# Performance work log

Measured on AMD Instinct MI355X. Metric: run time of the kernel, lower is better.

## Reference

```python
"""One layer of a hybrid decoder trunk: Hymba-style parallel head groups (GLA + sliding-window GQA with sinks)
wrapped in a Conformer-style macaron pair of half-step SwiGLU FFNs, with Gemma-2 sandwich RMSNorm and 16 prepended
learned meta tokens.

Inputs:  x (BATCH, SEQ, D_MODEL) float32 plus per-layer parameters (stacked over DEPTH).
Output:  (BATCH, SEQ, D_MODEL); meta-token positions are dropped.
"""
import jax, jax.numpy as jnp
from jax import lax
import numpy as np

D_MODEL = 1024
BATCH = 2
SEQ = 8192
DEPTH = 1

N_META = 16
D_MIX = D_MODEL
GLA_WIDTH = D_MIX // 2
GLA_HEADS = 4
GLA_DV = GLA_WIDTH // GLA_HEADS
GLA_DK = GLA_DV // 2
GLA_KEY_WIDTH = GLA_HEADS * GLA_DK
GLA_GATE_RANK = 16
GLA_TAU = 16.0
GLA_CHUNK = 64
SWA_WIDTH = D_MIX - GLA_WIDTH
SWA_HEAD_DIM = 64
SWA_Q_HEADS = SWA_WIDTH // SWA_HEAD_DIM
SWA_KV_HEADS = 2
SWA_GROUP = SWA_Q_HEADS // SWA_KV_HEADS
SWA_KV_WIDTH = SWA_KV_HEADS * SWA_HEAD_DIM
WINDOW = 128
SWA_BLOCK = 128
ROPE_THETA = 10000.0
D_FF = 256 * ((8 * D_MODEL // 3 + 255) // 256)
NORM_EPS = 1e-6
NEG_INF = -1e30

IN_SPLITS = (GLA_KEY_WIDTH, GLA_KEY_WIDTH, GLA_WIDTH, GLA_WIDTH, GLA_GATE_RANK,
             SWA_WIDTH, SWA_KV_WIDTH, SWA_KV_WIDTH)
D_IN = sum(IN_SPLITS)


def rms_norm(x, w):
    xf = x.astype(jnp.float32)
    y = xf * lax.rsqrt(jnp.mean(xf * xf, axis=-1, keepdims=True) + NORM_EPS)
    return (y * w.astype(jnp.float32)).astype(x.dtype)


def swiglu(x, w_gate, w_up, w_down):
    return (jax.nn.silu(x @ w_gate) * (x @ w_up)) @ w_down


def rope(x, pos):
    hd = x.shape[-1]
    inv_freq = 1.0 / (ROPE_THETA ** (jnp.arange(0, hd, 2, dtype=jnp.float32) / hd))
    ang = pos.astype(jnp.float32)[:, None] * inv_freq[None, :]
    ang = jnp.concatenate([ang, ang], axis=-1)[:, None, :]
    xf = x.astype(jnp.float32)
    x1, x2 = jnp.split(xf, 2, axis=-1)
    rot = jnp.concatenate([-x2, x1], axis=-1)
    return (xf * jnp.cos(ang) + rot * jnp.sin(ang)).astype(x.dtype)


def gla_chunked(q, k, v, log_a):
    """Gated linear attention S_t = diag(a_t) S_{t-1} + k_t^T v_t, o_t = q_t S_t, in chunks of GLA_CHUNK.
    q, k, log_a: (B, L, H, dk); v: (B, L, H, dv). Sequence is front-padded so that the leading
    (meta) positions form their own partial chunk. Returns (B, L, H, dv)."""
    B, L, H, dk = q.shape
    dv = v.shape[-1]
    C = GLA_CHUNK
    pad = (-L) % C
    n = (L + pad) // C

    def to_chunks(t):
        t = jnp.pad(t, ((0, 0), (pad, 0), (0, 0), (0, 0)))
        return t.reshape(B, n, C, H, t.shape[-1]).transpose(1, 0, 3, 2, 4).astype(jnp.float32)

    qc = to_chunks(q) * (dk ** -0.5)
    kc = to_chunks(k)
    vc = to_chunks(v)
    bc = jnp.cumsum(to_chunks(log_a), axis=3)
    causal = jnp.tril(jnp.ones((C, C), dtype=bool))[None, None, :, :, None]

    def step(S, inp):
        qi, ki, vi, bi = inp
        diff = bi[:, :, :, None, :] - bi[:, :, None, :, :]
        decay = jnp.exp(jnp.where(causal, diff, -jnp.inf))
        attn = jnp.einsum('bhid,bhjd,bhijd->bhij', qi, ki, decay)
        o = jnp.einsum('bhij,bhjv->bhiv', attn, vi) + \
            jnp.einsum('bhid,bhdv->bhiv', qi * jnp.exp(bi), S)
        b_last = bi[:, :, -1:, :]
        S = jnp.exp(b_last[:, :, 0, :])[..., None] * S + \
            jnp.einsum('bhjd,bhjv->bhdv', ki * jnp.exp(b_last - bi), vi)
        return S, o

    S0 = jnp.zeros((B, H, dk, dv), jnp.float32)
    _, o = lax.scan(step, S0, (qc, kc, vc, bc))
    o = o.transpose(1, 0, 3, 2, 4).reshape(B, n * C, H, dv)[:, pad:]
    return o.astype(v.dtype)


def swa_with_sinks(q, k, v, sinks):
    """Causal sliding-window GQA (window WINDOW) in banded blocks, meta-token keys always visible,
    per-head learned sink logit in the softmax denominator.
    q (B, L, HQ, hd), k/v (B, L, HKV, hd), sinks (HQ,). Returns (B, L, HQ, hd)."""
    B, L, HQ, hd = q.shape
    T = SWA_BLOCK
    KV, G = SWA_KV_HEADS, SWA_GROUP
    pad = (-L) % T
    Lp = L + pad
    nb = Lp // T
    qb = jnp.pad(q, ((0, 0), (pad, 0), (0, 0), (0, 0))).reshape(B, nb, T, KV, G, hd)
    kp = jnp.pad(k, ((0, 0), (pad + T, 0), (0, 0), (0, 0))).reshape(B, nb + 1, T, KV, hd)
    vp = jnp.pad(v, ((0, 0), (pad + T, 0), (0, 0), (0, 0))).reshape(B, nb + 1, T, KV, hd)
    k_band = jnp.concatenate([kp[:, :-1], kp[:, 1:]], axis=2)
    v_band = jnp.concatenate([vp[:, :-1], vp[:, 1:]], axis=2)
    k_meta = k[:, :N_META]
    v_meta = v[:, :N_META]

    qpos = (jnp.arange(Lp) - pad).reshape(nb, T)
    kpos_all = (jnp.arange(Lp + T) - pad - T).reshape(nb + 1, T)
    kpos = jnp.concatenate([kpos_all[:-1], kpos_all[1:]], axis=1)
    dq = qpos[:, :, None]
    dk_ = kpos[:, None, :]
    band_mask = (dk_ >= N_META) & (dk_ <= dq) & (dq - dk_ < WINDOW)
    meta_mask = jnp.arange(N_META)[None, None, :] <= dq
    mask = jnp.concatenate([band_mask, meta_mask], axis=-1)

    scale = hd ** -0.5
    s_band = jnp.einsum('bntkgd,bnskd->bnkgts', qb, k_band).astype(jnp.float32)
    s_meta = jnp.einsum('bntkgd,bmkd->bnkgtm', qb, k_meta).astype(jnp.float32)
    s = jnp.concatenate([s_band, s_meta], axis=-1) * scale
    s = jnp.where(mask[None, :, None, None], s, NEG_INF)
    sink = sinks.astype(jnp.float32).reshape(KV, G)[None, None, :, :, None, None]
    m = jnp.maximum(jnp.max(s, axis=-1, keepdims=True), sink)
    p = jnp.exp(s - m)
    p = p / (jnp.sum(p, axis=-1, keepdims=True) + jnp.exp(sink - m))
    p = p.astype(v.dtype)
    o = jnp.einsum('bnkgts,bnskd->bntkgd', p[..., :2 * T], v_band) + \
        jnp.einsum('bnkgtm,bmkd->bntkgd', p[..., 2 * T:], v_meta)
    return o.reshape(B, Lp, HQ, hd)[:, pad:]


def hybrid_mixer(h, w_in, gla_w_a2, gla_b_a, gla_out_norm, swa_sinks, swa_out_norm, w_out):
    """Parallel head groups over the same normalised input h (B, L, D_MODEL)."""
    B, L, _ = h.shape
    pos = jnp.arange(L, dtype=jnp.int32)
    proj = h @ w_in
    offsets = [int(o) for o in np.cumsum(IN_SPLITS)[:-1]]
    gq, gk, gv, gg, ga, sq, sk, sv = jnp.split(proj, offsets, axis=-1)

    log_a = jax.nn.log_sigmoid((ga @ gla_w_a2 + gla_b_a).astype(jnp.float32)) / GLA_TAU
    o_gla = gla_chunked(gq.reshape(B, L, GLA_HEADS, GLA_DK),
                        gk.reshape(B, L, GLA_HEADS, GLA_DK),
                        gv.reshape(B, L, GLA_HEADS, GLA_DV),
                        log_a.reshape(B, L, GLA_HEADS, GLA_DK))
    o_gla = rms_norm(o_gla, gla_out_norm) * jax.nn.silu(gg.reshape(B, L, GLA_HEADS, GLA_DV))
    o_gla = o_gla.reshape(B, L, GLA_WIDTH)

    q = rope(sq.reshape(B, L, SWA_Q_HEADS, SWA_HEAD_DIM), pos)
    k = rope(sk.reshape(B, L, SWA_KV_HEADS, SWA_HEAD_DIM), pos)
    v = sv.reshape(B, L, SWA_KV_HEADS, SWA_HEAD_DIM)
    o_swa = swa_with_sinks(q, k, v, swa_sinks).reshape(B, L, SWA_WIDTH)
    o_swa = rms_norm(o_swa, swa_out_norm)

    return jnp.concatenate([o_gla, o_swa], axis=-1) @ w_out


def setup_inputs(seed: int = 0) -> dict:
    key = jax.random.key(seed)
    ks = jax.random.split(key, 24)
    f32 = jnp.float32
    nrm = lambda k, shape, s: jax.random.normal(k, shape, f32) * s
    gain = lambda k, shape: 1.0 + 0.05 * jax.random.normal(k, shape, f32)
    Dp = DEPTH
    return {
        "x": jax.random.normal(ks[0], (BATCH, SEQ, D_MODEL), f32),
        "meta_tokens": nrm(ks[1], (N_META, D_MODEL), 1.0),
        "ffn1_pre_norm": gain(ks[2], (Dp, D_MODEL)),
        "ffn1_w_gate": nrm(ks[3], (Dp, D_MODEL, D_FF), D_MODEL ** -0.5),
        "ffn1_w_up": nrm(ks[4], (Dp, D_MODEL, D_FF), D_MODEL ** -0.5),
        "ffn1_w_down": nrm(ks[5], (Dp, D_FF, D_MODEL), D_FF ** -0.5),
        "ffn1_post_norm": gain(ks[6], (Dp, D_MODEL)),
        "mix_pre_norm": gain(ks[7], (Dp, D_MODEL)),
        "w_in": nrm(ks[8], (Dp, D_MODEL, D_IN), D_MODEL ** -0.5),
        "gla_w_a2": nrm(ks[9], (Dp, GLA_GATE_RANK, GLA_KEY_WIDTH), GLA_GATE_RANK ** -0.5),
        "gla_b_a": nrm(ks[10], (Dp, GLA_KEY_WIDTH), 0.1),
        "gla_out_norm": gain(ks[11], (Dp, GLA_DV)),
        "swa_sinks": nrm(ks[12], (Dp, SWA_Q_HEADS), 0.5),
        "swa_out_norm": gain(ks[13], (Dp, SWA_WIDTH)),
        "w_out": nrm(ks[14], (Dp, D_MIX, D_MODEL), D_MIX ** -0.5),
        "mix_post_norm": gain(ks[15], (Dp, D_MODEL)),
        "ffn2_pre_norm": gain(ks[16], (Dp, D_MODEL)),
        "ffn2_w_gate": nrm(ks[17], (Dp, D_MODEL, D_FF), D_MODEL ** -0.5),
        "ffn2_w_up": nrm(ks[18], (Dp, D_MODEL, D_FF), D_MODEL ** -0.5),
        "ffn2_w_down": nrm(ks[19], (Dp, D_FF, D_MODEL), D_FF ** -0.5),
        "ffn2_post_norm": gain(ks[20], (Dp, D_MODEL)),
    }


def reference(x, meta_tokens, ffn1_pre_norm, ffn1_w_gate, ffn1_w_up, ffn1_w_down, ffn1_post_norm,
              mix_pre_norm, w_in, gla_w_a2, gla_b_a, gla_out_norm, swa_sinks, swa_out_norm, w_out,
              mix_post_norm, ffn2_pre_norm, ffn2_w_gate, ffn2_w_up, ffn2_w_down, ffn2_post_norm):
    B = x.shape[0]
    meta = jnp.broadcast_to(meta_tokens.astype(x.dtype)[None], (B, N_META, x.shape[-1]))
    h = jnp.concatenate([meta, x], axis=1)
    for l in range(DEPTH):
        f = swiglu(rms_norm(h, ffn1_pre_norm[l]), ffn1_w_gate[l], ffn1_w_up[l], ffn1_w_down[l])
        h = h + 0.5 * rms_norm(f, ffn1_post_norm[l])
        m = hybrid_mixer(rms_norm(h, mix_pre_norm[l]), w_in[l], gla_w_a2[l], gla_b_a[l],
                         gla_out_norm[l], swa_sinks[l], swa_out_norm[l], w_out[l])
        h = h + rms_norm(m, mix_post_norm[l])
        f = swiglu(rms_norm(h, ffn2_pre_norm[l]), ffn2_w_gate[l], ffn2_w_up[l], ffn2_w_down[l])
        h = h + 0.5 * rms_norm(f, ffn2_post_norm[l])
    return h[:, N_META:]
```

## Files before the change

### kernel.hip

```cpp
#include <hip/hip_runtime.h>
#include <hip/hip_cooperative_groups.h>
#include <cstdio>
#include <cstdint>
#include <cmath>
namespace pg8 {
#define PG8_LAS __attribute__((address_space(3)))
typedef unsigned short bf16_t;
typedef short bf16x8 __attribute__((ext_vector_type(8)));
typedef float f32x4 __attribute__((ext_vector_type(4)));
typedef unsigned u32x4 __attribute__((ext_vector_type(4)));
constexpr int BM = 256, BK = 64, HALF = 128, HTB = HALF * BK * 2  , STAGE_BYTES = 8 * HTB, NXCD = 8, WGM = 8;

__host__ __device__ __forceinline__ int lds_byte(int r, int c) { const int st = (r >> 4) * 2 + (c >> 5), rr = r & 15, cc = c & 31, ob = rr * 64 + cc * 2; return st * 1024 + (ob ^ (((ob >> 9) & 1) << 5)); }
__host__ __device__ __forceinline__ void stage_rc(int b, int& R, int& C) { const int st = b / 1024, sb = b % 1024, swz = sb ^ (((sb >> 9) & 1) << 5); R = (st >> 1) * 16 + swz / 64; C = (st & 1) * 32 + (swz % 64) / 2; }
__host__ __device__ __forceinline__ int perm32(int rho) { const int n = rho >> 4, i = rho & 15; return 8 * (i >> 2) + 4 * n + (i & 3); }

struct Unit { int pm, pn; };
struct Gemm { const bf16_t* A; const bf16_t* Bt; int M, N, K; };

struct StaticOrder {
    int nM, nN, nwg, G, c;
    __host__ __device__ void init(int M, int N, int G_, int c_) { nM = M / BM; nN = N / BM; nwg = nM * nN; G = G_; c = c_; }
    __host__ __device__ bool next(int i, Unit& u) const {
        const long L = (long)i * G + c; if (L >= nwg) return false;
// ... 202 lines not shown
#undef PG8_LDA
#undef PG8_LDB
#undef PG8_MMA
#undef PG8_WAIT_V
#undef PG8_WAIT_L
#undef PG8_BAR
#undef PG8_SCHED
}
}

namespace cg = cooperative_groups;
typedef unsigned short bf16;
typedef float f32x4 __attribute__((ext_vector_type(4)));
typedef short bf16x8 __attribute__((ext_vector_type(8)));
typedef short s16x4 __attribute__((ext_vector_type(4)));
typedef unsigned u32x2 __attribute__((ext_vector_type(2)));
typedef unsigned u32x4 __attribute__((ext_vector_type(4)));

constexpr int D = 1024, FF = 2816, SEQ = 8192, NX = 16384, NMETA = 16, NR = NX + NMETA, NRP = 16640;
constexpr int NGU = 2 * FF, NPROJ = 2560;
constexpr float EPS = 1e-6f;
constexpr int NTHREADS = 512, NWAVES = 8;
constexpr int LDS_BYTES = 147456;

constexpr size_t SZ_WGU = (size_t)NGU * D * 2, SZ_WD = (size_t)D * FF * 2, SZ_WIN = (size_t)NPROJ * D * 2, SZ_WOUT = (size_t)D * D * 2;
constexpr size_t WS_WGU1 = 0, WS_WD1 = WS_WGU1 + SZ_WGU, WS_WIN = WS_WD1 + SZ_WD, WS_WOUT = WS_WIN + SZ_WIN, WS_WGU2 = WS_WOUT + SZ_WOUT, WS_WD2 = WS_WGU2 + SZ_WGU;
constexpr size_t WS_ROPE = WS_WD2 + SZ_WD, SZ_ROPE = (size_t)(SEQ + NMETA) * 64 * 4;
constexpr size_t WS_DL = WS_ROPE + SZ_ROPE, SZ_DL = (size_t)8 * 128 * 64 * 4;
constexpr size_t WS_A = WS_DL + SZ_DL, SZ_A = (size_t)NRP * D * 2;
constexpr size_t WS_F = WS_A + SZ_A, SZ_F = SZ_A;
constexpr size_t WS_ST = WS_F + SZ_F, SZ_ST = (size_t)8 * 128 * 8192 * 2;
constexpr size_t WS_ACT = WS_ST + SZ_ST, SZ_ACT = (size_t)NRP * FF * 2;
constexpr size_t WS_CTL = WS_ACT + SZ_ACT, SZ_CTL = 16384;
constexpr size_t WS_END = WS_CTL + SZ_CTL;
static_assert(WS_END <= (size_t)256 * 1024 * 1024, "ws map");
static_assert((size_t)8 * 128 * 8192 * 4 <= SZ_F, "UT fits in F");
constexpr size_t PO_GQ = 0, PO_GK = PO_GQ + (size_t)NRP * 256 * 2, PO_GV = PO_GK + (size_t)NRP * 256 * 2, PO_GG = PO_GV + (size_t)NRP * 512 * 2,
                 PO_SQ = PO_GG + (size_t)NRP * 512 * 2, PO_SK = PO_SQ + (size_t)NRP * 512 * 2, PO_SV = PO_SK + (size_t)NRP * 128 * 2, PO_GA = PO_SV + (size_t)NRP * 128 * 2,
                 PO_END = PO_GA + (size_t)NRP * 16 * 4;
static_assert(PO_END <= SZ_ACT, "projection outputs fit in ACT");

struct Params {
    const float *x, *meta, *n1pre, *wg1, *wu1, *wd1, *n1post, *nmixpre, *win, *wa2, *ba, *glanorm, *sinks, *swanorm, *wout, *nmixpost, *n2pre, *wg2, *wu2, *wd2, *n2post;
    float* out; unsigned char* ws;
};

__device__ __forceinline__ unsigned f2bf(float f) { unsigned u = __builtin_bit_cast(unsigned, f); return (u + 0x7fffu + ((u >> 16) & 1u)) >> 16; }
__device__ __forceinline__ unsigned pk2(float lo, float hi) { return f2bf(lo) | (f2bf(hi) << 16); }
__device__ __forceinline__ float bf2f(unsigned short b) { return __builtin_bit_cast(float, (unsigned)b << 16); }
__device__ __forceinline__ float wave_sum(float v) {
#pragma unroll
    for (int o = 1; o < 64; o <<= 1) v += __shfl_xor(v, o);
    return v;
}
__device__ __forceinline__ f32x4 mma16(bf16x8 first, bf16x8 second, f32x4 c) { return __builtin_amdgcn_mfma_f32_16x16x32_bf16(first, second, c, 0, 0, 0); }

__device__ __forceinline__ void transpose_item(const float* W, int Nsrc, int K, int srccol, int nvalid, bf16* WT, int destrow0, int kb, float* scr, int lane) {
    const int k0 = 64 * kb, c = lane & 31;
#pragma unroll 8
    for (int i = 0; i < 32; ++i) { const int kk = 2 * i + (lane >> 5); scr[kk * 33 + c] = (c < nvalid) ? W[(size_t)(k0 + kk) * Nsrc + srccol + c] : 0.f; }
    asm volatile("s_waitcnt lgkmcnt(0)" ::: "memory");
    const int c8 = lane & 7;
#pragma unroll
    for (int j = 0; j < 4; ++j) { const int n = (lane >> 3) + 8 * j; const float* s = scr + (8 * c8) * 33 + n;
        u32x4 o; o.x = pk2(s[0 * 33], s[1 * 33]); o.y = pk2(s[2 * 33], s[3 * 33]); o.z = pk2(s[4 * 33], s[5 * 33]); o.w = pk2(s[6 * 33], s[7 * 33]);
        *(u32x4*)(WT + (size_t)(destrow0 + n) * K + k0 + 8 * c8) = o; }
    asm volatile("s_waitcnt lgkmcnt(0)" ::: "memory");
}
__device__ __forceinline__ void rms_row_to_bf16(const float* xrow, const float* w, bf16* orow, int lane) {
    f32x4 v[4]; float s = 0.f;
#pragma unroll
    for (int j = 0; j < 4; ++j) { v[j] = *(const f32x4*)(xrow + 4 * lane + 256 * j); s += (v[j].x * v[j].x + v[j].y * v[j].y) + (v[j].z * v[j].z + v[j].w * v[j].w); }
    const float r = 1.f / sqrtf(wave_sum(s) * (1.f / D) + EPS);
#pragma unroll
    for (int j = 0; j < 4; ++j) { const f32x4 ww = *(const f32x4*)(w + 4 * lane + 256 * j); const f32x4 o = v[j] * r * ww;
        u32x2 p; p.x = pk2(o.x, o.y); p.y = pk2(o.z, o.w); *(u32x2*)(orow + 4 * lane + 256 * j) = p; }
}
__device__ __forceinline__ void p0_prologue(const Params& P, unsigned char* sm, int gw, int NGW, int wave, int lane) {
    unsigned char* ws = P.ws;
    float* scr = (float*)(sm + wave * 16384);
    constexpr int I_GU = 16 * 176, I_D = 44 * 32, I_IN = 16 * 80, I_OUT = 16 * 32;
    constexpr int NITEMS = 2 * I_GU + 2 * I_D + I_IN + I_OUT;
    for (int it = gw; it < NITEMS; it += NGW) {
        int r = it;
        if (r < 2 * I_GU) {
            const int which = r / I_GU; r -= which * I_GU; const int kb = r / 176, gi = r % 176, pn = gi >> 3, sub = gi & 7;
            const float* W = which == 0 ? ((sub >> 2) ? P.wu1 : P.wg1) : ((sub >> 2) ? P.wu2 : P.wg2);
// ... 42 lines not shown
            s2 += (h[j].x * h[j].x + h[j].y * h[j].y) + (h[j].z * h[j].z + h[j].w * h[j].w); }
        if (Hdst && row < NX) {
#pragma unroll
            for (int j = 0; j < 4; ++j) *(f32x4*)(Hdst + (size_t)row * D + 4 * lane + 256 * j) = h[j];
        }
        if (HAS_NEXT) {
            const float r2 = 1.f / sqrtf(wave_sum(s2) * (1.f / D) + EPS);
#pragma unroll
            for (int j = 0; j < 4; ++j) { const f32x4 w = *(const f32x4*)(wnext + 4 * lane + 256 * j); const f32x4 o = h[j] * r2 * w;
                u32x2 p; p.x = pk2(o.x, o.y); p.y = pk2(o.z, o.w); *(u32x2*)(Adst + (size_t)row * D + 4 * lane + 256 * j) = p; }
        }
    }
}

__device__ __forceinline__ void meta_down(const bf16* ACT, const bf16* Wd_t, bf16* F, unsigned char* sm, int wave, int lane) {
    const int g = blockIdx.x; if (g >= 64) return;
    const int fr = lane & 15, fq = lane >> 4;
    f32x4 acc = (f32x4){0.f, 0.f, 0.f, 0.f};
    const bf16* ap = ACT + (size_t)(NX + fr) * FF + wave * 352 + 8 * fq;
    const bf16* bp = Wd_t + (size_t)(16 * g + fr) * FF + wave * 352 + 8 * fq;
#pragma unroll
    for (int s = 0; s < 11; ++s) { const bf16x8 a = *(const bf16x8*)(ap + 32 * s), b = *(const bf16x8*)(bp + 32 * s); acc = mma16(b, a, acc); }
    f32x4* red = (f32x4*)sm;
    red[wave * 64 + lane] = acc;
    __syncthreads();
    if (wave == 0) { f32x4 t = red[lane];
#pragma unroll
        for (int w = 1; w < 8; ++w) t = t + red[w * 64 + lane];
        u32x2 p; p.x = pk2(t.x, t.y); p.y = pk2(t.z, t.w); *(u32x2*)(F + (size_t)(NX + fr) * D + 16 * g + 4 * fq) = p; }
    __syncthreads();
}

__device__ __forceinline__ int gla_row(int b, int c, int t) { return c == 0 ? (t < 48 ? -1 : NX + t - 48) : b * SEQ + (c - 1) * 64 + t; }
constexpr int GL_L = 0, GL_TOT = 16384, GL_GAS = 18432, GL_WA = 22528, GL_BIAS = 26624, GL_QS = 26880, GL_KS = 36096, GL_PS = 45312, GL_VT = 54528, GL_SS = 72960;
__device__ __forceinline__ void gla_cumlog(const Params& P, const float* GA, unsigned char* sm, int b, int h, int c, int tid) {
    float* L = (float*)(sm + GL_L); float* TOT = (float*)(sm + GL_TOT); float* GAS = (float*)(sm + GL_GAS); float* WA = (float*)(sm + GL_WA); float* BIAS = (float*)(sm + GL_BIAS);
    for (int idx = tid; idx < 1024; idx += NTHREADS) { const int t = idx >> 4, r = idx & 15; const int row = gla_row(b, c, t); GAS[idx] = row >= 0 ? GA[(size_t)row * 16 + r] : 0.f; }
    for (int idx = tid; idx < 1024; idx += NTHREADS) { const int r = idx >> 6, d = idx & 63; WA[idx] = P.wa2[r * 256 + h * 64 + d]; }
    if (tid < 64) BIAS[tid] = P.ba[h * 64 + tid];
    __syncthreads();
    for (int idx = tid; idx < 4096; idx += NTHREADS) { const int t = idx >> 6, d = idx & 63; float z = BIAS[d];
#pragma unroll
        for (int r = 0; r < 16; ++r) z += GAS[t * 16 + r] * WA[r * 64 + d];
        const float la = -(fmaxf(-z, 0.f) + log1pf(expf(-fabsf(z)))) * (1.f / 16.f);
        L[idx] = (gla_row(b, c, t) >= 0) ? la : 0.f; }
    __syncthreads();
    { const int seg = tid >> 6, d = tid & 63; float run = 0.f;
#pragma unroll
      for (int i = 0; i < 8; ++i) { run += L[(8 * seg + i) * 64 + d]; L[(8 * seg + i) * 64 + d] = run; }
      TOT[seg * 64 + d] = run; }
    __syncthreads();
    { const int seg = tid >> 6, d = tid & 63; float off = 0.f;
      for (int s = 0; s < seg; ++s) off += TOT[s * 64 + d];
#pragma unroll
      for (int i = 0; i < 8; ++i) L[(8 * seg + i) * 64 + d] += off; }
    __syncthreads();
}
__device__ __forceinline__ void gla_phase_a(const Params& P, unsigned char* sm, int tid, int wave, int lane) {
    unsigned char* ws = P.ws;
    const bf16* GK = (const bf16*)(ws + WS_ACT + PO_GK); const bf16* GV = (const bf16*)(ws + WS_ACT + PO_GV); const float* GA = (const float*)(ws + WS_ACT + PO_GA);
    float* UT = (float*)(ws + WS_F); float* DL = (float*)(ws + WS_DL);
    float* L = (float*)(sm + GL_L); bf16* KT = (bf16*)(sm + GL_KS); bf16* VT = (bf16*)(sm + GL_VT);
    const int fr = lane & 15, fq = lane >> 4;
    for (int item = blockIdx.x; item < 1024; item += gridDim.x) {
        const int bh = item >> 7, c = item & 127, b = bh >> 2, h = bh & 3;
        gla_cumlog(P, GA, sm, b, h, c, tid);
        for (int idx = tid; idx < 4096; idx += NTHREADS) { const int j = idx >> 6, d = idx & 63; const int row = gla_row(b, c, j);
            const float kv = row >= 0 ? bf2f(GK[(size_t)row * 256 + h * 64 + d]) : 0.f;
            KT[d * 72 + j] = (bf16)f2bf(kv * expf(L[63 * 64 + d] - L[j * 64 + d])); }
        for (int idx = tid; idx < 8192; idx += NTHREADS) { const int j = idx >> 7, v = idx & 127; const int row = gla_row(b, c, j);
            VT[v * 72 + j] = row >= 0 ? GV[(size_t)row * 512 + h * 128 + v] : (bf16)0; }
        __syncthreads();
        f32x4 acc[4];
#pragma unroll
        for (int dt = 0; dt < 4; ++dt) acc[dt] = (f32x4){0.f, 0.f, 0.f, 0.f};
#pragma unroll
        for (int s = 0; s < 2; ++s) { const bf16x8 vf = *(const bf16x8*)(VT + (16 * wave + fr) * 72 + 32 * s + 8 * fq);
#pragma unroll
            for (int dt = 0; dt < 4; ++dt) { const bf16x8 kf = *(const bf16x8*)(KT + (16 * dt + fr) * 72 + 32 * s + 8 * fq); acc[dt] = mma16(kf, vf, acc[dt]); } }
        float* up = UT + (size_t)item * 8192 + (16 * wave + fr) * 64 + 4 * fq;
#pragma unroll
        for (int dt = 0; dt < 4; ++dt) *(f32x4*)(up + 16 * dt) = acc[dt];
        if (tid < 64) DL[item * 64 + tid] = expf(L[63 * 64 + tid]);
        __syncthreads();
    }
}
__device__ __forceinline__ void gla_phase_b(const Params& P, int tid) {
    unsigned char* ws = P.ws;
    const float* UT = (const float*)(ws + WS_F); const float* DL = (const float*)(ws + WS_DL); bf16* ST = (bf16*)(ws + WS_ST);
    if (tid >= 256) return;
    for (int e = blockIdx.x * 256 + tid; e < 65536; e += gridDim.x * 256) {
        const int bh = e >> 13, idx = e & 8191, d = idx & 63; float S = 0.f;
        for (int c0 = 0; c0 < 128; c0 += 16) { float u[16], dl[16];
#pragma unroll
            for (int k = 0; k < 16; ++k) { u[k] = UT[(size_t)(bh * 128 + c0 + k) * 8192 + idx]; dl[k] = DL[(bh * 128 + c0 + k) * 64 + d]; }
#pragma unroll
            for (int k = 0; k < 16; ++k) { S = dl[k] * S + u[k]; ST[(size_t)(bh * 128 + c0 + k) * 8192 + idx] = (bf16)f2bf(S); } }
    }
}
__device__ __forceinline__ void gla_phase_c(const Params& P, unsigned char* sm, int tid, int wave, int lane) {
    unsigned char* ws = P.ws;
    const bf16* GQ = (const bf16*)(ws + WS_ACT + PO_GQ); const bf16* GK = (const bf16*)(ws + WS_ACT + PO_GK); const bf16* GV = (const bf16*)(ws + WS_ACT + PO_GV);
    const bf16* GG = (const bf16*)(ws + WS_ACT + PO_GG); const float* GA = (const float*)(ws + WS_ACT + PO_GA);
    const bf16* ST = (const bf16*)(ws + WS_ST); bf16* MIX = (bf16*)(ws + WS_A);
    float* L = (float*)(sm + GL_L); bf16* QS = (bf16*)(sm + GL_QS); bf16* KS = (bf16*)(sm + GL_KS); bf16* PS = (bf16*)(sm + GL_PS); bf16* VT = (bf16*)(sm + GL_VT); float* SS = (float*)(sm + GL_SS);
    const int fr = lane & 15, fq = lane >> 4;
    for (int item = blockIdx.x; item < 1024; item += gridDim.x) {
        const int bh = item >> 7, xc = item & 127, b = bh >> 2, h = bh & 3; const int rowb = b * SEQ + xc * 64;
        gla_cumlog(P, GA, sm, b, h, xc + 1, tid);
        for (int idx = tid; idx < 4096; idx += NTHREADS) { const int i = idx >> 6, d = idx & 63; const float bb = L[idx];
            QS[i * 72 + d] = (bf16)f2bf(bf2f(GQ[(size_t)(rowb + i) * 256 + h * 64 + d]) * expf(bb) * 0.125f);
            KS[i * 72 + d] = (bf16)f2bf(bf2f(GK[(size_t)(rowb + i) * 256 + h * 64 + d]) * expf(-bb)); }
        for (int idx = tid; idx < 8192; idx += NTHREADS) { const int j = idx >> 7, v = idx & 127; VT[v * 72 + j] = GV[(size_t)(rowb + j) * 512 + h * 128 + v]; }
        __syncthreads();
#pragma unroll
        for (int tt2 = 0; tt2 < 2; ++tt2) { const int tt = wave + 8 * tt2, it = tt >> 2, jt = tt & 3; f32x4 a = (f32x4){0.f, 0.f, 0.f, 0.f};
            if (jt <= it) {
#pragma unroll
                for (int s = 0; s < 2; ++s) { const bf16x8 kf = *(const bf16x8*)(KS + (16 * jt + fr) * 72 + 32 * s + 8 * fq), qf = *(const bf16x8*)(QS + (16 * it + fr) * 72 + 32 * s + 8 * fq); a = mma16(kf, qf, a); }
                if (jt == it) {
#pragma unroll
                    for (int e = 0; e < 4; ++e) if (4 * fq + e > fr) a[e] = 0.f;
                }
            }
            u32x2 p; p.x = pk2(a[0], a[1]); p.y = pk2(a[2], a[3]); *(u32x2*)(PS + (16 * it + fr) * 72 + 16 * jt + 4 * fq) = p; }
        __syncthreads();
        f32x4 acc[4];
#pragma unroll
        for (int it = 0; it < 4; ++it) acc[it] = (f32x4){0.f, 0.f, 0.f, 0.f};
        const bf16* stp = ST + (size_t)item * 8192 + (16 * wave + fr) * 64 + 8 * fq;
#pragma unroll
        for (int s = 0; s < 2; ++s) { const bf16x8 vf = *(const bf16x8*)(VT + (16 * wave + fr) * 72 + 32 * s + 8 * fq); const bf16x8 sf = *(const bf16x8*)(stp + 32 * s);
#pragma unroll
            for (int it = 0; it < 4; ++it) { const bf16x8 pf = *(const bf16x8*)(PS + (16 * it + fr) * 72 + 32 * s + 8 * fq), qf = *(const bf16x8*)(QS + (16 * it + fr) * 72 + 32 * s + 8 * fq);
                acc[it] = mma16(vf, pf, acc[it]); acc[it] = mma16(sf, qf, acc[it]); } }
#pragma unroll
        for (int it = 0; it < 4; ++it) { float p = (acc[it][0] * acc[it][0] + acc[it][1] * acc[it][1]) + (acc[it][2] * acc[it][2] + acc[it][3] * acc[it][3]);
            p += __shfl_xor(p, 16); p += __shfl_xor(p, 32); if (fq == 0) SS[wave * 64 + 16 * it + fr] = p; }
        __syncthreads();
        const f32x4 gw4 = *(const f32x4*)(P.glanorm + 16 * wave + 4 * fq);
#pragma unroll
        for (int it = 0; it < 4; ++it) { const int i = 16 * it + fr; float tot = 0.f;
#pragma unroll
            for (int w = 0; w < 8; ++w) tot += SS[w * 64 + i];
            const float r = 1.f / sqrtf(tot * (1.f / 128.f) + EPS);
            const u32x2 gb = *(const u32x2*)(GG + (size_t)(rowb + i) * 512 + h * 128 + 16 * wave + 4 * fq);
            const f32x4 gg = (f32x4){bf2f((unsigned short)(gb.x & 0xffffu)), bf2f((unsigned short)(gb.x >> 16)), bf2f((unsigned short)(gb.y & 0xffffu)), bf2f((unsigned short)(gb.y >> 16))};
            const f32x4 o = acc[it] * r * gw4 * gg;
            u32x2 p; p.x = pk2(o.x, o.y); p.y = pk2(o.z, o.w); *(u32x2*)(MIX + (size_t)(rowb + i) * D + h * 128 + 16 * wave + 4 * fq) = p; }
        __syncthreads();
    }
}

constexpr int SW_KS = 0, SW_KROW = 72, SW_VT = 2 * 208 * 72 * 2  , SW_VROW = 212, SW_SS = SW_VT + 2 * 64 * 212 * 2  ;
static_assert(SW_SS + 2048 <= 131072, "swa lds");
__device__ __forceinline__ void swa_phase(const Params& P, unsigned char* sm, int tid, int wave, int lane) {
    unsigned char* ws = P.ws;
    const bf16* SQ = (const bf16*)(ws + WS_ACT + PO_SQ); const bf16* SK = (const bf16*)(ws + WS_ACT + PO_SK); const bf16* SV = (const bf16*)(ws + WS_ACT + PO_SV);
    bf16* MIX = (bf16*)(ws + WS_A);
    bf16* Ks = (bf16*)(sm + SW_KS); bf16* VTs = (bf16*)(sm + SW_VT); float* SS = (float*)(sm + SW_SS);
    const int fr = lane & 15, fq = lane >> 4, hq = wave, kvh = wave >> 2;
    const float sink = P.sinks[hq];
    constexpr float LOG2E = 1.4426950408889634f;
    for (int item = blockIdx.x; item < 256; item += gridDim.x) {
        const int b = item >> 7, t0 = (item & 127) * 64, rowb = b * SEQ;
        for (int idx = tid; idx < 208 * 16; idx += NTHREADS) { const int kk = idx >> 4, ch = idx & 15, hd = ch >> 3, c8 = ch & 7;
            int row; if (kk < 192) { const int xk = t0 - 128 + kk; row = xk >= 0 ? rowb + xk : -1; } else row = NX + kk - 192;
            u32x4 kq = (u32x4){0u, 0u, 0u, 0u}, vq = kq;
            if (row >= 0) { kq = *(const u32x4*)(SK + (size_t)row * 128 + hd * 64 + c8 * 8); vq = *(const u32x4*)(SV + (size_t)row * 128 + hd * 64 + c8 * 8); }
            *(u32x4*)(Ks + (hd * 208 + kk) * SW_KROW + c8 * 8) = kq;
            bf16* vp = VTs + (hd * 64 + c8 * 8) * SW_VROW + kk;
            vp[0 * SW_VROW] = (bf16)(vq.x & 0xffffu); vp[1 * SW_VROW] = (bf16)(vq.x >> 16); vp[2 * SW_VROW] = (bf16)(vq.y & 0xffffu); vp[3 * SW_VROW] = (bf16)(vq.y >> 16);
            vp[4 * SW_VROW] = (bf16)(vq.z & 0xffffu); vp[5 * SW_VROW] = (bf16)(vq.z >> 16); vp[6 * SW_VROW] = (bf16)(vq.w & 0xffffu); vp[7 * SW_VROW] = (bf16)(vq.w >> 16); }
        __syncthreads();
        f32x4 o[4][4];
#pragma unroll
        for (int g = 0; g < 4; ++g) {
            const bf16* qp = SQ + (size_t)(rowb + t0 + 16 * g + fr) * 512 + hq * 64 + 8 * fq;
            const bf16x8 q0 = *(const bf16x8*)qp, q1 = *(const bf16x8*)(qp + 32);
            f32x4 s[10];
#pragma unroll
            for (int u = 0; u < 10; ++u) { const int k0 = (u < 9) ? 16 * (g + u) : 192; const bf16* kp = Ks + (kvh * 208 + k0 + fr) * SW_KROW + 8 * fq;
                const bf16x8 kf0 = *(const bf16x8*)kp, kf1 = *(const bf16x8*)(kp + 32);
                s[u] = mma16(kf0, q0, (f32x4){0.f, 0.f, 0.f, 0.f}); s[u] = mma16(kf1, q1, s[u]); }
// ... 138 lines not shown
#endif
__global__ void __launch_bounds__(NTHREADS, 2) hybrid_fwd(Params P) {
    extern __shared__ __attribute__((aligned(16))) unsigned char lds[];
    cg::grid_group grid = cg::this_grid();
    const int tid = threadIdx.x, lane = tid & 63, wave = __builtin_amdgcn_readfirstlane(tid >> 6);
    const int G = gridDim.x, gw = blockIdx.x * NWAVES + wave, NGW = G * NWAVES;
    unsigned char* ws = P.ws;
    PG8_LAS unsigned char* ring = (PG8_LAS unsigned char*)lds;
    bf16* A = (bf16*)(ws + WS_A); bf16* F = (bf16*)(ws + WS_F); bf16* ACT = (bf16*)(ws + WS_ACT);

    if (tid < 2) ((volatile LAS unsigned*)(lds + 131072))[tid] = 0u;
    if (blockIdx.x == 0) for (int i = tid; i < (int)(SZ_CTL / 4); i += NTHREADS) __hip_atomic_store((unsigned*)(ws + WS_CTL) + i, 0u, __ATOMIC_RELAXED, __HIP_MEMORY_SCOPE_AGENT);
    for (int rep = 0; rep < REP_P0; ++rep) { p0_prologue(P, lds, gw, NGW, wave, lane); __syncthreads(); }
    grid.sync();
    (void)xcd_barrier_post((unsigned*)(ws + WS_CTL), (volatile LAS unsigned*)(lds + 131072));
#define GRID_BAR() do { XcdBarrier b_; b_.bar = (unsigned*)(P.ws + WS_CTL); b_.x = xb_xcc_id(); b_.st = (volatile LAS unsigned*)(lds + 131072); xcd_barrier(b_); } while (0)
    for (int rep = 0; rep < EXTRA_SYNC; ++rep) GRID_BAR();
    for (int rep = 0; rep < REP_P1; ++rep)
    { pg8::Gemm g{A, (const bf16*)(ws + WS_WGU1), NRP, NGU, D}; pg8::StaticOrder S; S.init(NRP, NGU, G, (int)blockIdx.x); pg8::EpiSwiglu E{ACT, FF};
      pg8::gemm_phase<pg8::EpiSwiglu, pg8::StaticOrder, true, true>(ring, g, S, E); }
    GRID_BAR();
    { meta_down(ACT, (const bf16*)(ws + WS_WD1), F, lds, wave, lane);
      pg8::Gemm g{ACT, (const bf16*)(ws + WS_WD1), NX, D, FF}; pg8::StaticOrder S; S.init(NX, D, G, (int)blockIdx.x); pg8::EpiPlain E{F, D};
      pg8::gemm_phase<pg8::EpiPlain, pg8::StaticOrder, true, true>(ring, g, S, E); }
    GRID_BAR();
    for (int rep = 0; rep < REP_P3; ++rep) rowpass<true>(F, P.x, P.meta, NR, 0.5f, P.n1post, P.nmixpre, P.out, A, gw, NGW, lane);
    GRID_BAR();
    { pg8::Gemm g{A, (const bf16*)(ws + WS_WIN), NRP, NPROJ, D}; pg8::StaticOrder S; S.init(NRP, NPROJ, G, (int)blockIdx.x);
      unsigned char* po = ws + WS_ACT;
      pg8::EpiProj E{(bf16*)(po + PO_GQ), (bf16*)(po + PO_GK), (bf16*)(po + PO_GV), (bf16*)(po + PO_GG), (bf16*)(po + PO_SQ), (bf16*)(po + PO_SK), (bf16*)(po + PO_SV), (float*)(po + PO_GA), (const float*)(ws + WS_ROPE)};
      pg8::gemm_phase<pg8::EpiProj, pg8::StaticOrder, true, true>(ring, g, S, E); }
    GRID_BAR();
    for (int rep = 0; rep < REP_SWA; ++rep) swa_phase(P, lds, tid, wave, lane);
    for (int rep = 0; rep < REP_GA; ++rep) gla_phase_a(P, lds, tid, wave, lane);
    GRID_BAR();
    for (int rep = 0; rep < REP_GB; ++rep) gla_phase_b(P, tid);
    GRID_BAR();
    for (int rep = 0; rep < REP_GC; ++rep) gla_phase_c(P, lds, tid, wave, lane);
    GRID_BAR();
    { pg8::Gemm g{A, (const bf16*)(ws + WS_WOUT), NX, D, D}; pg8::StaticOrder S; S.init(NX, D, G, (int)blockIdx.x); pg8::EpiPlain E{F, D};
      pg8::gemm_phase<pg8::EpiPlain, pg8::StaticOrder, true, true>(ring, g, S, E); }
    GRID_BAR();
    rowpass<true>(F, P.out, P.meta, NX, 1.0f, P.nmixpost, P.n2pre, P.out, A, gw, NGW, lane);
    GRID_BAR();
    { pg8::Gemm g{A, (const bf16*)(ws + WS_WGU2), NX, NGU, D}; pg8::StaticOrder S; S.init(NX, NGU, G, (int)blockIdx.x); pg8::EpiSwiglu E{ACT, FF};
      pg8::gemm_phase<pg8::EpiSwiglu, pg8::StaticOrder, true, true>(ring, g, S, E); }
    GRID_BAR();
    { pg8::Gemm g{ACT, (const bf16*)(ws + WS_WD2), NX, D, FF}; pg8::StaticOrder S; S.init(NX, D, G, (int)blockIdx.x); pg8::EpiPlain E{F, D};
      pg8::gemm_phase<pg8::EpiPlain, pg8::StaticOrder, true, true>(ring, g, S, E); }
    GRID_BAR();
    rowpass<false>(F, P.out, P.meta, NX, 0.5f, P.n2post, nullptr, P.out, nullptr, gw, NGW, lane);
}

extern "C" void kernel_launch(void* const* d_in, const int* in_sizes, int n_in, void* d_out, int out_size, void* d_ws, size_t ws_size, hipStream_t stream) {
    static int grid = 0;
    if (grid == 0) {
        if (n_in != 21 || in_sizes[0] != NX * D || out_size != NX * D || ws_size < WS_END) { fprintf(stderr, "kernel_launch: unexpected problem shape (n_in %d, ws %zu)\n", n_in, ws_size); grid = -1; return; }
        int dev = 0, cus = 0, per_cu = 0;
        (void)hipGetDevice(&dev); (void)hipDeviceGetAttribute(&cus, hipDeviceAttributeMultiprocessorCount, dev);
        if (hipFuncSetAttribute((const void*)hybrid_fwd, hipFuncAttributeMaxDynamicSharedMemorySize, LDS_BYTES) != hipSuccess) { fprintf(stderr, "kernel_launch: hipFuncSetAttribute failed\n"); grid = -1; return; }
        if (hipOccupancyMaxActiveBlocksPerMultiprocessor(&per_cu, (const void*)hybrid_fwd, NTHREADS, LDS_BYTES) != hipSuccess || per_cu < 1) { fprintf(stderr, "kernel_launch: occupancy query says %d\n", per_cu); per_cu = 1; }
        (void)hipGetLastError();
        grid = cus;
    }
    if (grid < 0) return;
    Params p{};
    const float** pp = (const float**)&p;
// ... 7 lines not shown
```

Before: 982.9 us.

## Compute GLA cumulative decay once in phase A and prescale Q/K for phase C

Replaces the per-chunk shared-memory cumulative log-decay computation with a wave-level prefix scan (shfl_up) done once in phase A. Phase A now writes the decay-scaled Q and K back in place and a transposed V to a new workspace buffer, so phase C no longer recomputes the cumulative log or stages Q/K/V through LDS. Phase C reads MFMA fragments directly from global memory and hoists the gate and state loads. Phase A also uses fast exp2/log intrinsics and double-buffered LDS, at the cost of an extra 16 MB workspace and in-place mutation of the projection outputs.

```diff
diff --git a/kernel.hip b/kernel.hip
--- a/kernel.hip
+++ b/kernel.hip
@@ -258,7 +258,8 @@
 constexpr size_t WS_ST = WS_F + SZ_F, SZ_ST = (size_t)8 * 128 * 8192 * 2;
 constexpr size_t WS_ACT = WS_ST + SZ_ST, SZ_ACT = (size_t)NRP * FF * 2;
 constexpr size_t WS_CTL = WS_ACT + SZ_ACT, SZ_CTL = 16384;
-constexpr size_t WS_END = WS_CTL + SZ_CTL;
+constexpr size_t WS_GVT = WS_CTL + SZ_CTL, SZ_GVT = (size_t)8 * 128 * 8192 * 2;
+constexpr size_t WS_END = WS_GVT + SZ_GVT;
 static_assert(WS_END <= (size_t)256 * 1024 * 1024, "ws map");
 static_assert((size_t)8 * 128 * 8192 * 4 <= SZ_F, "UT fits in F");
 constexpr size_t PO_GQ = 0, PO_GK = PO_GQ + (size_t)NRP * 256 * 2, PO_GV = PO_GK + (size_t)NRP * 256 * 2, PO_GG = PO_GV + (size_t)NRP * 512 * 2,
@@ -279,6 +280,8 @@
     for (int o = 1; o < 64; o <<= 1) v += __shfl_xor(v, o);
     return v;
 }
+__device__ __forceinline__ float fexp(float x) { return __builtin_amdgcn_exp2f(x * 1.4426950408889634f); }
+__device__ __forceinline__ float flog(float x) { return __builtin_amdgcn_logf(x) * 0.6931471805599453f; }
 __device__ __forceinline__ f32x4 mma16(bf16x8 first, bf16x8 second, f32x4 c) { return __builtin_amdgcn_mfma_f32_16x16x32_bf16(first, second, c, 0, 0, 0); }
 
 __device__ __forceinline__ void transpose_item(const float* W, int Nsrc, int K, int srccol, int nvalid, bf16* WT, int destrow0, int kb, float* scr, int lane) {
@@ -387,58 +390,83 @@
 }
 
 __device__ __forceinline__ int gla_row(int b, int c, int t) { return c == 0 ? (t < 48 ? -1 : NX + t - 48) : b * SEQ + (c - 1) * 64 + t; }
-constexpr int GL_L = 0, GL_TOT = 16384, GL_GAS = 18432, GL_WA = 22528, GL_BIAS = 26624, GL_QS = 26880, GL_KS = 36096, GL_PS = 45312, GL_VT = 54528, GL_SS = 72960;
-__device__ __forceinline__ void gla_cumlog(const Params& P, const float* GA, unsigned char* sm, int b, int h, int c, int tid) {
-    float* L = (float*)(sm + GL_L); float* TOT = (float*)(sm + GL_TOT); float* GAS = (float*)(sm + GL_GAS); float* WA = (float*)(sm + GL_WA); float* BIAS = (float*)(sm + GL_BIAS);
-    for (int idx = tid; idx < 1024; idx += NTHREADS) { const int t = idx >> 4, r = idx & 15; const int row = gla_row(b, c, t); GAS[idx] = row >= 0 ? GA[(size_t)row * 16 + r] : 0.f; }
-    for (int idx = tid; idx < 1024; idx += NTHREADS) { const int r = idx >> 6, d = idx & 63; WA[idx] = P.wa2[r * 256 + h * 64 + d]; }
-    if (tid < 64) BIAS[tid] = P.ba[h * 64 + tid];
-    __syncthreads();
-    for (int idx = tid; idx < 4096; idx += NTHREADS) { const int t = idx >> 6, d = idx & 63; float z = BIAS[d];
-#pragma unroll
-        for (int r = 0; r < 16; ++r) z += GAS[t * 16 + r] * WA[r * 64 + d];
-        const float la = -(fmaxf(-z, 0.f) + log1pf(expf(-fabsf(z)))) * (1.f / 16.f);
-        L[idx] = (gla_row(b, c, t) >= 0) ? la : 0.f; }
-    __syncthreads();
-    { const int seg = tid >> 6, d = tid & 63; float run = 0.f;
-#pragma unroll
-      for (int i = 0; i < 8; ++i) { run += L[(8 * seg + i) * 64 + d]; L[(8 * seg + i) * 64 + d] = run; }
-      TOT[seg * 64 + d] = run; }
-    __syncthreads();
-    { const int seg = tid >> 6, d = tid & 63; float off = 0.f;
-      for (int s = 0; s < seg; ++s) off += TOT[s * 64 + d];
-#pragma unroll
-      for (int i = 0; i < 8; ++i) L[(8 * seg + i) * 64 + d] += off; }
-    __syncthreads();
-}
+constexpr int GLA_KT = 0, GLA_VT = 9216, GLA_BUF = 27648;
+constexpr int GLC_PS = 0, GLC_SS = 9216;
 __device__ __forceinline__ void gla_phase_a(const Params& P, unsigned char* sm, int tid, int wave, int lane) {
     unsigned char* ws = P.ws;
-    const bf16* GK = (const bf16*)(ws + WS_ACT + PO_GK); const bf16* GV = (const bf16*)(ws + WS_ACT + PO_GV); const float* GA = (const float*)(ws + WS_ACT + PO_GA);
-    float* UT = (float*)(ws + WS_F); float* DL = (float*)(ws + WS_DL);
-    float* L = (float*)(sm + GL_L); bf16* KT = (bf16*)(sm + GL_KS); bf16* VT = (bf16*)(sm + GL_VT);
-    const int fr = lane & 15, fq = lane >> 4;
-    for (int item = blockIdx.x; item < 1024; item += gridDim.x) {
-        const int bh = item >> 7, c = item & 127, b = bh >> 2, h = bh & 3;
-        gla_cumlog(P, GA, sm, b, h, c, tid);
-        for (int idx = tid; idx < 4096; idx += NTHREADS) { const int j = idx >> 6, d = idx & 63; const int row = gla_row(b, c, j);
-            const float kv = row >= 0 ? bf2f(GK[(size_t)row * 256 + h * 64 + d]) : 0.f;
-            KT[d * 72 + j] = (bf16)f2bf(kv * expf(L[63 * 64 + d] - L[j * 64 + d])); }
-        for (int idx = tid; idx < 8192; idx += NTHREADS) { const int j = idx >> 7, v = idx & 127; const int row = gla_row(b, c, j);
-            VT[v * 72 + j] = row >= 0 ? GV[(size_t)row * 512 + h * 128 + v] : (bf16)0; }
-        __syncthreads();
-        f32x4 acc[4];
-#pragma unroll
-        for (int dt = 0; dt < 4; ++dt) acc[dt] = (f32x4){0.f, 0.f, 0.f, 0.f};
-#pragma unroll
-        for (int s = 0; s < 2; ++s) { const bf16x8 vf = *(const bf16x8*)(VT + (16 * wave + fr) * 72 + 32 * s + 8 * fq);
-#pragma unroll
-            for (int dt = 0; dt < 4; ++dt) { const bf16x8 kf = *(const bf16x8*)(KT + (16 * dt + fr) * 72 + 32 * s + 8 * fq); acc[dt] = mma16(kf, vf, acc[dt]); } }
-        float* up = UT + (size_t)item * 8192 + (16 * wave + fr) * 64 + 4 * fq;
-#pragma unroll
-        for (int dt = 0; dt < 4; ++dt) *(f32x4*)(up + 16 * dt) = acc[dt];
-        if (tid < 64) DL[item * 64 + tid] = expf(L[63 * 64 + tid]);
-        __syncthreads();
-    }
+    bf16* GQ = (bf16*)(ws + WS_ACT + PO_GQ); bf16* GK = (bf16*)(ws + WS_ACT + PO_GK); const bf16* GV = (const bf16*)(ws + WS_ACT + PO_GV); const float* GA = (const float*)(ws + WS_ACT + PO_GA);
+    float* UT = (float*)(ws + WS_F); float* DL = (float*)(ws + WS_DL); bf16* GVT = (bf16*)(ws + WS_GVT);
+    const int fr = lane & 15, fq = lane >> 4, t = lane;
+    int buf = 0;
+    for (int pidx = blockIdx.x; pidx < 1032; pidx += gridDim.x) {
+        const int bh = pidx / 129, c = pidx - bh * 129, b = bh >> 2, h = bh & 3;
+        { buf ^= 1;
+            bf16* KT = (bf16*)(sm + buf * GLA_BUF + GLA_KT); bf16* VT = (bf16*)(sm + buf * GLA_BUF + GLA_VT);
+            const int row = gla_row(b, c, t);
+            f32x4 g4[4];
+#pragma unroll
+            for (int i = 0; i < 4; ++i) g4[i] = row >= 0 ? *(const f32x4*)(GA + (size_t)row * 16 + 4 * i) : (f32x4){0.f, 0.f, 0.f, 0.f};
+            float z[8];
+            { const f32x4 b0 = *(const f32x4*)(P.ba + h * 64 + 8 * wave), b1 = *(const f32x4*)(P.ba + h * 64 + 8 * wave + 4);
+              z[0] = b0.x; z[1] = b0.y; z[2] = b0.z; z[3] = b0.w; z[4] = b1.x; z[5] = b1.y; z[6] = b1.z; z[7] = b1.w; }
+#pragma unroll
+            for (int r = 0; r < 16; ++r) { const float* wa = P.wa2 + r * 256 + h * 64 + 8 * wave; const f32x4 w0 = *(const f32x4*)wa, w1 = *(const f32x4*)(wa + 4); const float g = g4[r >> 2][r & 3];
+                z[0] += g * w0.x; z[1] += g * w0.y; z[2] += g * w0.z; z[3] += g * w0.w; z[4] += g * w1.x; z[5] += g * w1.y; z[6] += g * w1.z; z[7] += g * w1.w; }
+            float bc[8], bl[8];
+#pragma unroll
+            for (int dd = 0; dd < 8; ++dd) { float la = (row >= 0) ? -(fmaxf(-z[dd], 0.f) + flog(1.f + fexp(-fabsf(z[dd])))) * (1.f / 16.f) : 0.f;
+#pragma unroll
+                for (int o = 1; o < 64; o <<= 1) { const float y = __shfl_up(la, o); if (lane >= o) la += y; }
+                bc[dd] = la; bl[dd] = __shfl(la, 63); }
+            float k[8];
+            { u32x4 kr = (u32x4){0u, 0u, 0u, 0u}; if (row >= 0) kr = *(const u32x4*)(GK + (size_t)row * 256 + h * 64 + 8 * wave);
+              k[0] = bf2f((unsigned short)(kr.x & 0xffffu)); k[1] = bf2f((unsigned short)(kr.x >> 16)); k[2] = bf2f((unsigned short)(kr.y & 0xffffu)); k[3] = bf2f((unsigned short)(kr.y >> 16));
+              k[4] = bf2f((unsigned short)(kr.z & 0xffffu)); k[5] = bf2f((unsigned short)(kr.z >> 16)); k[6] = bf2f((unsigned short)(kr.w & 0xffffu)); k[7] = bf2f((unsigned short)(kr.w >> 16)); }
+            if (c <= 127) {
+#pragma unroll
+                for (int dd = 0; dd < 8; ++dd) KT[(8 * wave + dd) * 72 + t] = (bf16)f2bf(k[dd] * fexp(bl[dd] - bc[dd]));
+                if (lane == 63) {
+#pragma unroll
+                    for (int dd = 0; dd < 8; ++dd) DL[(bh * 128 + c) * 64 + 8 * wave + dd] = fexp(bc[dd]);
+                }
+            }
+            if (c >= 1) {
+                const u32x4 qr = *(const u32x4*)(GQ + (size_t)row * 256 + h * 64 + 8 * wave);
+                float q[8];
+                q[0] = bf2f((unsigned short)(qr.x & 0xffffu)); q[1] = bf2f((unsigned short)(qr.x >> 16)); q[2] = bf2f((unsigned short)(qr.y & 0xffffu)); q[3] = bf2f((unsigned short)(qr.y >> 16));
+                q[4] = bf2f((unsigned short)(qr.z & 0xffffu)); q[5] = bf2f((unsigned short)(qr.z >> 16)); q[6] = bf2f((unsigned short)(qr.w & 0xffffu)); q[7] = bf2f((unsigned short)(qr.w >> 16));
+                float e[8];
+#pragma unroll
+                for (int dd = 0; dd < 8; ++dd) { e[dd] = fexp(bc[dd]); q[dd] = q[dd] * e[dd] * 0.125f; k[dd] = k[dd] * __builtin_amdgcn_rcpf(e[dd]); }
+                u32x4 qo, ko; qo.x = pk2(q[0], q[1]); qo.y = pk2(q[2], q[3]); qo.z = pk2(q[4], q[5]); qo.w = pk2(q[6], q[7]);
+                ko.x = pk2(k[0], k[1]); ko.y = pk2(k[2], k[3]); ko.z = pk2(k[4], k[5]); ko.w = pk2(k[6], k[7]);
+                *(u32x4*)(GQ + (size_t)row * 256 + h * 64 + 8 * wave) = qo; *(u32x4*)(GK + (size_t)row * 256 + h * 64 + 8 * wave) = ko;
+            }
+            { u32x4 v0 = (u32x4){0u, 0u, 0u, 0u}, v1 = v0;
+              if (row >= 0) { v0 = *(const u32x4*)(GV + (size_t)row * 512 + h * 128 + 16 * wave); v1 = *(const u32x4*)(GV + (size_t)row * 512 + h * 128 + 16 * wave + 8); }
+              bf16* vp = VT + (16 * wave) * 72 + t;
+              vp[0 * 72] = (bf16)(v0.x & 0xffffu); vp[1 * 72] = (bf16)(v0.x >> 16); vp[2 * 72] = (bf16)(v0.y & 0xffffu); vp[3 * 72] = (bf16)(v0.y >> 16);
+              vp[4 * 72] = (bf16)(v0.z & 0xffffu); vp[5 * 72] = (bf16)(v0.z >> 16); vp[6 * 72] = (bf16)(v0.w & 0xffffu); vp[7 * 72] = (bf16)(v0.w >> 16);
+              vp[8 * 72] = (bf16)(v1.x & 0xffffu); vp[9 * 72] = (bf16)(v1.x >> 16); vp[10 * 72] = (bf16)(v1.y & 0xffffu); vp[11 * 72] = (bf16)(v1.y >> 16);
+              vp[12 * 72] = (bf16)(v1.z & 0xffffu); vp[13 * 72] = (bf16)(v1.z >> 16); vp[14 * 72] = (bf16)(v1.w & 0xffffu); vp[15 * 72] = (bf16)(v1.w >> 16); }
+            __syncthreads();
+            if (c <= 127) {
+                f32x4 acc[4];
+#pragma unroll
+                for (int dt = 0; dt < 4; ++dt) acc[dt] = (f32x4){0.f, 0.f, 0.f, 0.f};
+#pragma unroll
+                for (int s = 0; s < 2; ++s) { const bf16x8 vf = *(const bf16x8*)(VT + (16 * wave + fr) * 72 + 32 * s + 8 * fq);
+#pragma unroll
+                    for (int dt = 0; dt < 4; ++dt) { const bf16x8 kf = *(const bf16x8*)(KT + (16 * dt + fr) * 72 + 32 * s + 8 * fq); acc[dt] = mma16(kf, vf, acc[dt]); } }
+                float* up = UT + (size_t)(bh * 128 + c) * 8192 + (16 * wave + fr) * 64 + 4 * fq;
+#pragma unroll
+                for (int dt = 0; dt < 4; ++dt) *(f32x4*)(up + 16 * dt) = acc[dt];
+            }
+            if (c >= 1) { const int v = tid >> 2, tq = tid & 3; const bf16* src = VT + v * 72 + 16 * tq; bf16* dst = GVT + (size_t)(bh * 128 + c - 1) * 8192 + v * 64 + 16 * tq;
+                *(u32x4*)dst = *(const u32x4*)src; *(u32x4*)(dst + 8) = *(const u32x4*)(src + 8); }
+        }
+    }
+    __syncthreads();
 }
 __device__ __forceinline__ void gla_phase_b(const Params& P, int tid) {
     unsigned char* ws = P.ws;
@@ -455,56 +483,57 @@
 }
 __device__ __forceinline__ void gla_phase_c(const Params& P, unsigned char* sm, int tid, int wave, int lane) {
     unsigned char* ws = P.ws;
-    const bf16* GQ = (const bf16*)(ws + WS_ACT + PO_GQ); const bf16* GK = (const bf16*)(ws + WS_ACT + PO_GK); const bf16* GV = (const bf16*)(ws + WS_ACT + PO_GV);
-    const bf16* GG = (const bf16*)(ws + WS_ACT + PO_GG); const float* GA = (const float*)(ws + WS_ACT + PO_GA);
-    const bf16* ST = (const bf16*)(ws + WS_ST); bf16* MIX = (bf16*)(ws + WS_A);
-    float* L = (float*)(sm + GL_L); bf16* QS = (bf16*)(sm + GL_QS); bf16* KS = (bf16*)(sm + GL_KS); bf16* PS = (bf16*)(sm + GL_PS); bf16* VT = (bf16*)(sm + GL_VT); float* SS = (float*)(sm + GL_SS);
+    const bf16* GQ = (const bf16*)(ws + WS_ACT + PO_GQ); const bf16* GK = (const bf16*)(ws + WS_ACT + PO_GK); const bf16* GVT = (const bf16*)(ws + WS_GVT);
+    const bf16* GG = (const bf16*)(ws + WS_ACT + PO_GG); const bf16* ST = (const bf16*)(ws + WS_ST); bf16* MIX = (bf16*)(ws + WS_A);
+    bf16* PS = (bf16*)(sm + GLC_PS); float* SS = (float*)(sm + GLC_SS);
     const int fr = lane & 15, fq = lane >> 4;
     for (int item = blockIdx.x; item < 1024; item += gridDim.x) {
         const int bh = item >> 7, xc = item & 127, b = bh >> 2, h = bh & 3; const int rowb = b * SEQ + xc * 64;
-        gla_cumlog(P, GA, sm, b, h, xc + 1, tid);
-        for (int idx = tid; idx < 4096; idx += NTHREADS) { const int i = idx >> 6, d = idx & 63; const float bb = L[idx];
-            QS[i * 72 + d] = (bf16)f2bf(bf2f(GQ[(size_t)(rowb + i) * 256 + h * 64 + d]) * expf(bb) * 0.125f);
-            KS[i * 72 + d] = (bf16)f2bf(bf2f(GK[(size_t)(rowb + i) * 256 + h * 64 + d]) * expf(-bb)); }
-        for (int idx = tid; idx < 8192; idx += NTHREADS) { const int j = idx >> 7, v = idx & 127; VT[v * 72 + j] = GV[(size_t)(rowb + j) * 512 + h * 128 + v]; }
-        __syncthreads();
+        const bf16* qb = GQ + (size_t)(rowb + fr) * 256 + h * 64 + 8 * fq; const bf16* kb = GK + (size_t)(rowb + fr) * 256 + h * 64 + 8 * fq;
 #pragma unroll
         for (int tt2 = 0; tt2 < 2; ++tt2) { const int tt = wave + 8 * tt2, it = tt >> 2, jt = tt & 3; f32x4 a = (f32x4){0.f, 0.f, 0.f, 0.f};
             if (jt <= it) {
 #pragma unroll
-                for (int s = 0; s < 2; ++s) { const bf16x8 kf = *(const bf16x8*)(KS + (16 * jt + fr) * 72 + 32 * s + 8 * fq), qf = *(const bf16x8*)(QS + (16 * it + fr) * 72 + 32 * s + 8 * fq); a = mma16(kf, qf, a); }
+                for (int s = 0; s < 2; ++s) { const bf16x8 kf = *(const bf16x8*)(kb + (size_t)(16 * jt) * 256 + 32 * s), qf = *(const bf16x8*)(qb + (size_t)(16 * it) * 256 + 32 * s); a = mma16(kf, qf, a); }
                 if (jt == it) {
 #pragma unroll
                     for (int e = 0; e < 4; ++e) if (4 * fq + e > fr) a[e] = 0.f;
                 }
             }
             u32x2 p; p.x = pk2(a[0], a[1]); p.y = pk2(a[2], a[3]); *(u32x2*)(PS + (16 * it + fr) * 72 + 16 * jt + 4 * fq) = p; }
+        const bf16* vtp = GVT + (size_t)item * 8192 + (16 * wave + fr) * 64 + 8 * fq; const bf16* stp = ST + (size_t)item * 8192 + (16 * wave + fr) * 64 + 8 * fq;
+        bf16x8 vf[2], sf[2], qf[4][2];
+#pragma unroll
+        for (int s = 0; s < 2; ++s) { vf[s] = *(const bf16x8*)(vtp + 32 * s); sf[s] = *(const bf16x8*)(stp + 32 * s);
+#pragma unroll
+            for (int it = 0; it < 4; ++it) qf[it][s] = *(const bf16x8*)(qb + (size_t)(16 * it) * 256 + 32 * s); }
         __syncthreads();
         f32x4 acc[4];
 #pragma unroll
         for (int it = 0; it < 4; ++it) acc[it] = (f32x4){0.f, 0.f, 0.f, 0.f};
-        const bf16* stp = ST + (size_t)item * 8192 + (16 * wave + fr) * 64 + 8 * fq;
-#pragma unroll
-        for (int s = 0; s < 2; ++s) { const bf16x8 vf = *(const bf16x8*)(VT + (16 * wave + fr) * 72 + 32 * s + 8 * fq); const bf16x8 sf = *(const bf16x8*)(stp + 32 * s);
-#pragma unroll
-            for (int it = 0; it < 4; ++it) { const bf16x8 pf = *(const bf16x8*)(PS + (16 * it + fr) * 72 + 32 * s + 8 * fq), qf = *(const bf16x8*)(QS + (16 * it + fr) * 72 + 32 * s + 8 * fq);
-                acc[it] = mma16(vf, pf, acc[it]); acc[it] = mma16(sf, qf, acc[it]); } }
+#pragma unroll
+        for (int s = 0; s < 2; ++s)
+#pragma unroll
+            for (int it = 0; it < 4; ++it) { const bf16x8 pf = *(const bf16x8*)(PS + (16 * it + fr) * 72 + 32 * s + 8 * fq);
+                acc[it] = mma16(vf[s], pf, acc[it]); acc[it] = mma16(sf[s], qf[it][s], acc[it]); }
 #pragma unroll
         for (int it = 0; it < 4; ++it) { float p = (acc[it][0] * acc[it][0] + acc[it][1] * acc[it][1]) + (acc[it][2] * acc[it][2] + acc[it][3] * acc[it][3]);
             p += __shfl_xor(p, 16); p += __shfl_xor(p, 32); if (fq == 0) SS[wave * 64 + 16 * it + fr] = p; }
+        const f32x4 gw4 = *(const f32x4*)(P.glanorm + 16 * wave + 4 * fq);
+        u32x2 gb[4];
+#pragma unroll
+        for (int it = 0; it < 4; ++it) gb[it] = *(const u32x2*)(GG + (size_t)(rowb + 16 * it + fr) * 512 + h * 128 + 16 * wave + 4 * fq);
         __syncthreads();
-        const f32x4 gw4 = *(const f32x4*)(P.glanorm + 16 * wave + 4 * fq);
 #pragma unroll
         for (int it = 0; it < 4; ++it) { const int i = 16 * it + fr; float tot = 0.f;
 #pragma unroll
             for (int w = 0; w < 8; ++w) tot += SS[w * 64 + i];
             const float r = 1.f / sqrtf(tot * (1.f / 128.f) + EPS);
-            const u32x2 gb = *(const u32x2*)(GG + (size_t)(rowb + i) * 512 + h * 128 + 16 * wave + 4 * fq);
-            const f32x4 gg = (f32x4){bf2f((unsigned short)(gb.x & 0xffffu)), bf2f((unsigned short)(gb.x >> 16)), bf2f((unsigned short)(gb.y & 0xffffu)), bf2f((unsigned short)(gb.y >> 16))};
+            const f32x4 gg = (f32x4){bf2f((unsigned short)(gb[it].x & 0xffffu)), bf2f((unsigned short)(gb[it].x >> 16)), bf2f((unsigned short)(gb[it].y & 0xffffu)), bf2f((unsigned short)(gb[it].y >> 16))};
             const f32x4 o = acc[it] * r * gw4 * gg;
             u32x2 p; p.x = pk2(o.x, o.y); p.y = pk2(o.z, o.w); *(u32x2*)(MIX + (size_t)(rowb + i) * D + h * 128 + 16 * wave + 4 * fq) = p; }
-        __syncthreads();
-    }
+    }
+    __syncthreads();
 }
 
 constexpr int SW_KS = 0, SW_KROW = 72, SW_VT = 2 * 208 * 72 * 2  , SW_VROW = 212, SW_SS = SW_VT + 2 * 64 * 212 * 2  ;
@@ -709,7 +738,7 @@
       pg8::gemm_phase<pg8::EpiProj, pg8::StaticOrder, true, true>(ring, g, S, E); }
     GRID_BAR();
     for (int rep = 0; rep < REP_SWA; ++rep) swa_phase(P, lds, tid, wave, lane);
-    for (int rep = 0; rep < REP_GA; ++rep) gla_phase_a(P, lds, tid, wave, lane);
+    gla_phase_a(P, lds, tid, wave, lane);
     GRID_BAR();
     for (int rep = 0; rep < REP_GB; ++rep) gla_phase_b(P, tid);
     GRID_BAR();
```

Result: faster. 934.5 us (-4.9%).
